# Kernel tuning notes

Hardware: AMD Instinct MI355X
Metric: run time of the kernel (lower is better)

The kernel has to match this reference:

```python
"""One-layer hybrid decoder trunk: parallel sliding-window GQA (with sinks) and HGRN2 branches, merged by per-channel sigmoid gates.

Inputs:
  x          (BATCH, SEQ, D_MODEL) float32 residual stream
  positions  (BATCH, SEQ) int32 token positions (rotary)
  per-layer parameters stacked on a leading DEPTH axis, plus a trunk-level
  HGRN2 lower-bound table (DEPTH + 1, HGRN_FORGET_WIDTH) and a final norm gain.
Output:
  (BATCH, SEQ, D_MODEL) final-RMSNorm'd residual stream.
"""
import jax, jax.numpy as jnp
from jax import lax
import numpy as np

D_MODEL = 2048
BATCH = 2
SEQ = 16384
DEPTH = 1

ATTN_HEADS = 16
ATTN_KV_HEADS = 4
ATTN_HEAD_DIM = 64
ATTN_GROUP = ATTN_HEADS // ATTN_KV_HEADS
ATTN_WIDTH = ATTN_HEADS * ATTN_HEAD_DIM
KV_WIDTH = ATTN_KV_HEADS * ATTN_HEAD_DIM
WINDOW = 128
ATTN_BLOCK = 128
ROPE_THETA = 10000.0

HGRN_WIDTH = D_MODEL // 2
HGRN_EXPAND = 128
HGRN_HEADS = HGRN_WIDTH // HGRN_EXPAND
HGRN_KEY_DIM = HGRN_EXPAND
HGRN_VALUE_DIM = HGRN_WIDTH // HGRN_HEADS
HGRN_FORGET_WIDTH = HGRN_HEADS * HGRN_KEY_DIM
HGRN_CHUNK = 64

NORM_EPS = 1e-6

IN_SPLITS = (
    ATTN_WIDTH,
    KV_WIDTH,
    KV_WIDTH,
    ATTN_WIDTH,
    HGRN_FORGET_WIDTH,
    HGRN_FORGET_WIDTH,
    HGRN_WIDTH,
    HGRN_WIDTH,
    D_MODEL,
    D_MODEL,
)
IN_WIDTH = int(sum(IN_SPLITS))
SPLIT_POINTS = tuple(int(s) for s in np.cumsum(IN_SPLITS)[:-1])


def rms_norm(x, gain):
    xf = x.astype(jnp.float32)
    y = xf * lax.rsqrt(jnp.mean(xf * xf, axis=-1, keepdims=True) + NORM_EPS)
    return (y * gain.astype(jnp.float32)).astype(x.dtype)


def rotary(x, positions):
    half = x.shape[-1] // 2
    inv_freq = ROPE_THETA ** (-jnp.arange(half, dtype=jnp.float32) / half)
    ang = positions.astype(jnp.float32)[..., None] * inv_freq
    cos = jnp.cos(ang)[:, :, None, :]
    sin = jnp.sin(ang)[:, :, None, :]
    xf = x.astype(jnp.float32)
    x1, x2 = xf[..., :half], xf[..., half:]
    return jnp.concatenate([x1 * cos - x2 * sin, x2 * cos + x1 * sin], axis=-1).astype(x.dtype)


def sliding_window_attention(q, k, v, sinks):
    B, T = q.shape[0], q.shape[1]
    nb = T // ATTN_BLOCK
    qb = q.reshape(B, nb, ATTN_BLOCK, ATTN_KV_HEADS, ATTN_GROUP, ATTN_HEAD_DIM)

    def with_prev(a):
        ab = a.reshape(B, nb, ATTN_BLOCK, ATTN_KV_HEADS, ATTN_HEAD_DIM)
        prev = jnp.pad(ab[:, :-1], ((0, 0), (1, 0), (0, 0), (0, 0), (0, 0)))
        return jnp.concatenate([prev, ab], axis=2)

    kb, vb = with_prev(k), with_prev(v)
    scores = jnp.einsum('bnqhgd,bnkhd->bnhgqk', qb, kb).astype(jnp.float32) * (ATTN_HEAD_DIM ** -0.5)
    q_pos = jnp.arange(ATTN_BLOCK)[:, None] + ATTN_BLOCK
    k_pos = jnp.arange(2 * ATTN_BLOCK)[None, :]
    rel = q_pos - k_pos
    band = (rel >= 0) & (rel < WINDOW)
    has_prev = (jnp.arange(nb) > 0)[:, None, None] | (k_pos >= ATTN_BLOCK)[None]
    mask = band[None] & has_prev
    scores = jnp.where(mask[None, :, None, None], scores, -jnp.inf)
    sink = jnp.broadcast_to(
        sinks.astype(jnp.float32).reshape(1, 1, ATTN_KV_HEADS, ATTN_GROUP, 1, 1),
        scores.shape[:-1] + (1,))
    probs = jax.nn.softmax(jnp.concatenate([scores, sink], axis=-1), axis=-1)[..., :-1]
    out = jnp.einsum('bnhgqk,bnkhd->bnqhgd', probs.astype(v.dtype), vb)
    return out.reshape(B, T, ATTN_WIDTH)


def hgrn2_chunked(q, k, v, log_f):
    B, T, H, dk = q.shape
    dv = v.shape[-1]
    nc = T // HGRN_CHUNK

    def to_chunks(a):
        return a.reshape(B, nc, HGRN_CHUNK, H, a.shape[-1]).transpose(1, 0, 2, 3, 4)

    qc, kc, vc = to_chunks(q), to_chunks(k), to_chunks(v)
    bc = jnp.cumsum(to_chunks(log_f), axis=2)
    causal = jnp.tril(jnp.ones((HGRN_CHUNK, HGRN_CHUNK), dtype=bool))[None, :, :, None, None]

    def step(S, inp):
        qt, kt, vt, bt = inp
        diff = bt[:, :, None] - bt[:, None, :]
        decay = jnp.exp(jnp.where(causal, diff, -jnp.inf))
        scores = jnp.einsum('bthd,bshd,btshd->bhts', qt, kt, decay)
        o_intra = jnp.einsum('bhts,bshv->bthv', scores, vt)
        o_inter = jnp.einsum('bthd,bhdv->bthv', qt * jnp.exp(bt), S)
        b_last = bt[:, -1]
        k_dec = kt * jnp.exp(b_last[:, None] - bt)
        S_new = jnp.exp(b_last)[..., None] * S + jnp.einsum('bshd,bshv->bhdv', k_dec, vt)
        return S_new, o_intra + o_inter

    S0 = jnp.zeros((B, H, dk, dv), dtype=jnp.float32)
    _, o = lax.scan(step, S0, (qc, kc, vc, bc))
    return o.transpose(1, 0, 2, 3, 4).reshape(B, T, H, dv)


def setup_inputs(seed: int = 0) -> dict:
    key = jax.random.key(seed)
    ks = jax.random.split(key, 11)
    f32 = jnp.float32
    x = jax.random.normal(ks[0], (BATCH, SEQ, D_MODEL), f32)
    positions = jnp.broadcast_to(jnp.arange(SEQ, dtype=jnp.int32), (BATCH, SEQ))
    norm_gain = 1.0 + 0.02 * jax.random.normal(ks[1], (DEPTH, D_MODEL), f32)
    w_in = jax.random.normal(ks[2], (DEPTH, D_MODEL, IN_WIDTH), f32) * D_MODEL ** -0.5
    attn_sinks = 0.5 * jax.random.normal(ks[3], (DEPTH, ATTN_HEADS), f32)
    hgrn_lower_bounds = 0.1 * jax.random.normal(ks[4], (DEPTH + 1, HGRN_FORGET_WIDTH), f32)
    hgrn_norm_gain = 1.0 + 0.02 * jax.random.normal(ks[5], (DEPTH, HGRN_HEADS, HGRN_VALUE_DIM), f32)
    w_attn_out = jax.random.normal(ks[6], (DEPTH, ATTN_WIDTH, D_MODEL), f32) * ATTN_WIDTH ** -0.5
    w_hgrn_out = jax.random.normal(ks[7], (DEPTH, HGRN_WIDTH, D_MODEL), f32) * HGRN_WIDTH ** -0.5
    w_o = jax.random.normal(ks[8], (DEPTH, D_MODEL, D_MODEL), f32) * D_MODEL ** -0.5
    final_norm_gain = 1.0 + 0.02 * jax.random.normal(ks[9], (D_MODEL,), f32)
    return {"x": x, "positions": positions, "norm_gain": norm_gain, "w_in": w_in,
            "attn_sinks": attn_sinks, "hgrn_lower_bounds": hgrn_lower_bounds,
            "hgrn_norm_gain": hgrn_norm_gain, "w_attn_out": w_attn_out,
            "w_hgrn_out": w_hgrn_out, "w_o": w_o, "final_norm_gain": final_norm_gain}


def reference(x, positions, norm_gain, w_in, attn_sinks, hgrn_lower_bounds, hgrn_norm_gain,
              w_attn_out, w_hgrn_out, w_o, final_norm_gain):
    B, T = x.shape[0], x.shape[1]
    lower_bounds = jnp.cumsum(jax.nn.softmax(hgrn_lower_bounds.astype(jnp.float32), axis=0), axis=0)
    for l in range(DEPTH):
        h = rms_norm(x, norm_gain[l])
        proj = h @ w_in[l]
        (aq, ak, av, a_gate, hq, hf, hi, h_gate, m_attn, m_hgrn) = jnp.split(proj, SPLIT_POINTS, axis=-1)

        aq = rotary(aq.reshape(B, T, ATTN_HEADS, ATTN_HEAD_DIM), positions)
        ak = rotary(ak.reshape(B, T, ATTN_KV_HEADS, ATTN_HEAD_DIM), positions)
        av = av.reshape(B, T, ATTN_KV_HEADS, ATTN_HEAD_DIM)
        attn = sliding_window_attention(aq, ak, av, attn_sinks[l])
        y_attn = (attn * jax.nn.silu(a_gate)) @ w_attn_out[l]

        lb = lower_bounds[l]
        hf32 = hf.astype(jnp.float32)
        forget = lb + (1.0 - lb) * jax.nn.sigmoid(hf32)
        log_f = jnp.log(forget)
        k_in = (1.0 - lb) * jax.nn.sigmoid(-hf32)
        q_r = jax.nn.silu(hq.astype(jnp.float32)) * (HGRN_KEY_DIM ** -0.5)
        heads_k = (B, T, HGRN_HEADS, HGRN_KEY_DIM)
        o = hgrn2_chunked(q_r.reshape(heads_k), k_in.reshape(heads_k),
                          hi.astype(jnp.float32).reshape(B, T, HGRN_HEADS, HGRN_VALUE_DIM),
                          log_f.reshape(heads_k))
        o = rms_norm(o, hgrn_norm_gain[l]).reshape(B, T, HGRN_WIDTH).astype(x.dtype)
        y_hgrn = (o * jax.nn.silu(h_gate)) @ w_hgrn_out[l]

        merged = jax.nn.sigmoid(m_attn) * y_attn + jax.nn.sigmoid(m_hgrn) * y_hgrn
        x = x + merged @ w_o[l]
    return rms_norm(x, final_norm_gain)
```

## Files before the change

kernel.hip:

```cpp
#include <hip/hip_runtime.h>
#include <hip/hip_cooperative_groups.h>
#include <cstdio>
namespace cg = cooperative_groups;

#define LAS __attribute__((address_space(3)))
typedef unsigned short bf16_t;
typedef short bf16x8 __attribute__((ext_vector_type(8)));
typedef float f32x4 __attribute__((ext_vector_type(4)));
typedef float f32x2 __attribute__((ext_vector_type(2)));
typedef unsigned u32x4 __attribute__((ext_vector_type(4)));
typedef unsigned u32x2 __attribute__((ext_vector_type(2)));

constexpr int NB = 2, NT = 16384, NTOK = NB * NT, DM = 2048, INW = 10752;
constexpr int OQ = 0, OKK = 1024, OV = 1280, OAG = 1536, OHQ = 2560, OHF = 3584, OHI = 4608, OHG = 5632, OMA = 6656, OMH = 8704;
constexpr int NCHUNK = NT / 64;
constexpr int NHU = NB * 8 * NCHUNK;
constexpr int NAU = NB * (NT / 128) * 4;

constexpr size_t WS_HA = 0;
constexpr size_t WS_WIN = WS_HA + (size_t)NTOK * DM * 2;
constexpr size_t WS_WAO = WS_WIN + (size_t)INW * DM * 2;
constexpr size_t WS_WHO = WS_WAO + (size_t)DM * 1024 * 2;
constexpr size_t WS_WO = WS_WHO + (size_t)DM * 1024 * 2;
constexpr size_t WS_PROJ = WS_WO + (size_t)DM * DM * 2;
// ... 239 lines not shown
    const int tid = threadIdx.x, wid = tid >> 6, lane = tid & 63;
    bf16_t* hA = (bf16_t*)(p.ws + WS_HA);
    for (int r = blockIdx.x * 8 + wid; r < NTOK; r += gridDim.x * 8) {
        const f32x4* xr = (const f32x4*)(p.x + (size_t)r * DM);
        f32x4 v[8]; float ss = 0.f;
#pragma unroll
        for (int i = 0; i < 8; ++i) { v[i] = xr[lane + 64 * i]; ss += v[i][0] * v[i][0] + v[i][1] * v[i][1] + v[i][2] * v[i][2] + v[i][3] * v[i][3]; }
        ss = wave_sum(ss);
        const float rstd = rsqrtf(ss * (1.0f / DM) + 1e-6f);
#pragma unroll
        for (int i = 0; i < 8; ++i) { const f32x4 g = ((const f32x4*)p.norm_gain)[lane + 64 * i];
            u32x2 w; w.x = cvt_pk_bf16(v[i][0] * rstd * g[0], v[i][1] * rstd * g[1]); w.y = cvt_pk_bf16(v[i][2] * rstd * g[2], v[i][3] * rstd * g[3]);
            *(u32x2*)(hA + (size_t)r * DM + (lane + 64 * i) * 4) = w; }
    }
    constexpr int T_IN = (DM / 64) * (INW / 64), T_AO = (1024 / 64) * (DM / 64), T_WO = (DM / 64) * (DM / 64);
    for (int t = blockIdx.x * 8 + wid; t < T_IN + 2 * T_AO + T_WO; t += gridDim.x * 8) {
        if (t < T_IN) transpose_tile_wave(p.w_in, DM, INW, (bf16_t*)(p.ws + WS_WIN), t, lane);
        else if (t < T_IN + T_AO) transpose_tile_wave(p.w_ao, 1024, DM, (bf16_t*)(p.ws + WS_WAO), t - T_IN, lane);
        else if (t < T_IN + 2 * T_AO) transpose_tile_wave(p.w_ho, 1024, DM, (bf16_t*)(p.ws + WS_WHO), t - T_IN - T_AO, lane);
        else transpose_tile_wave(p.w_o, DM, DM, (bf16_t*)(p.ws + WS_WO), t - T_IN - 2 * T_AO, lane);
    }
    f32x2* rope = (f32x2*)(p.ws + WS_ROPE);
    for (int idx = blockIdx.x * 512 + tid; idx < NTOK * 32; idx += gridDim.x * 512) {
        const int tok = idx >> 5, i = idx & 31;
        const float ang = (float)p.pos[tok] * c_inv_freq[i];
        const double a = (double)ang; const double kq = rint(a * 0.63661977236758134308);
        const double r = fma(-kq, 1.5707963267948966192, a) - kq * 6.123233995736766e-17;
        const double r2 = r * r;
        double sn = r2 * (-1.0 / 39916800.0) + (1.0 / 362880.0); sn = sn * r2 - (1.0 / 5040.0); sn = sn * r2 + (1.0 / 120.0); sn = sn * r2 - (1.0 / 6.0); sn = sn * r2 * r + r;
        double cs = r2 * (1.0 / 479001600.0) - (1.0 / 3628800.0); cs = cs * r2 + (1.0 / 40320.0); cs = cs * r2 - (1.0 / 720.0); cs = cs * r2 + (1.0 / 24.0); cs = cs * r2 - 0.5; cs = cs * r2 + 1.0;
        const int q = ((int)(long long)kq) & 3;
        const double c_ = (q == 0) ? cs : (q == 1) ? -sn : (q == 2) ? -cs : sn;
        const double s_ = (q == 0) ? sn : (q == 1) ? cs : (q == 2) ? -sn : -cs;
        f32x2 o; o.x = (float)c_; o.y = (float)s_; rope[idx] = o;
    }
}

constexpr int KS_STRIDE = 72;
constexpr int VT_STRIDE = 264;
__device__ __forceinline__ void attn_unit(const Params& p, unsigned char* shm, int unit) {
    const bf16_t* proj = (const bf16_t*)(p.ws + WS_PROJ);
    const f32x2* rope = (const f32x2*)(p.ws + WS_ROPE);
    bf16_t* Aatt = (bf16_t*)(p.ws + WS_AATT);
    bf16_t* Ks = (bf16_t*)shm;
    bf16_t* Vt = (bf16_t*)(shm + 256 * KS_STRIDE * 2);
    const int tid = threadIdx.x, wid = tid >> 6, lane = tid & 63, fr = lane & 15, fq = lane >> 4;
    const int kvh = unit & 3, blk = unit >> 2, n = blk & 127, b = blk >> 7;
    const int tq0 = b * NT + n * 128;
    const int tk0 = tq0 - 128;
    {
        const int key = tid & 255, hc = tid >> 8; const bool valid = (n > 0) || (key >= 128);
        u32x4 o1a = {0, 0, 0, 0}, o1b = {0, 0, 0, 0}, o2a = {0, 0, 0, 0}, o2b = {0, 0, 0, 0};
        if (valid) {
            const size_t tok = (size_t)(tk0 + key);
            const bf16_t* kp = proj + tok * INW + OKK + kvh * 64 + hc * 16;
            const u32x4 x1a = *(const u32x4*)kp, x1b = *(const u32x4*)(kp + 8), x2a = *(const u32x4*)(kp + 32), x2b = *(const u32x4*)(kp + 40);
            const f32x4* rp = (const f32x4*)(rope + tok * 32 + hc * 16);
            unsigned x1[8] = {x1a.x, x1a.y, x1a.z, x1a.w, x1b.x, x1b.y, x1b.z, x1b.w};
            unsigned x2[8] = {x2a.x, x2a.y, x2a.z, x2a.w, x2b.x, x2b.y, x2b.z, x2b.w};
            unsigned r1[8], r2[8];
#pragma unroll
            for (int i = 0; i < 8; ++i) { const f32x4 cs = rp[i];
                const float a0 = bflo(x1[i]), a1 = bfhi(x1[i]), b0 = bflo(x2[i]), b1 = bfhi(x2[i]);
                r1[i] = cvt_pk_bf16(a0 * cs[0] - b0 * cs[1], a1 * cs[2] - b1 * cs[3]);
                r2[i] = cvt_pk_bf16(b0 * cs[0] + a0 * cs[1], b1 * cs[2] + a1 * cs[3]); }
            o1a = (u32x4){r1[0], r1[1], r1[2], r1[3]}; o1b = (u32x4){r1[4], r1[5], r1[6], r1[7]};
            o2a = (u32x4){r2[0], r2[1], r2[2], r2[3]}; o2b = (u32x4){r2[4], r2[5], r2[6], r2[7]};
        }
        bf16_t* kd = Ks + key * KS_STRIDE + hc * 16;
        *(u32x4*)kd = o1a; *(u32x4*)(kd + 8) = o1b; *(u32x4*)(kd + 32) = o2a; *(u32x4*)(kd + 40) = o2b;
    }
    {
        const int kp = tid & 127, dc = tid >> 7; const bool valid = (n > 0) || (kp >= 64);
        u32x4 va0 = {0, 0, 0, 0}, va1 = {0, 0, 0, 0}, vb0 = {0, 0, 0, 0}, vb1 = {0, 0, 0, 0};
        if (valid) {
            const bf16_t* vp = proj + (size_t)(tk0 + 2 * kp) * INW + OV + kvh * 64 + dc * 16;
            va0 = *(const u32x4*)vp; va1 = *(const u32x4*)(vp + 8); vb0 = *(const u32x4*)(vp + INW); vb1 = *(const u32x4*)(vp + INW + 8);
        }
        const unsigned a[8] = {va0.x, va0.y, va0.z, va0.w, va1.x, va1.y, va1.z, va1.w};
        const unsigned c[8] = {vb0.x, vb0.y, vb0.z, vb0.w, vb1.x, vb1.y, vb1.z, vb1.w};
        unsigned* vd = (unsigned*)(Vt + (dc * 16) * VT_STRIDE + 2 * kp);
#pragma unroll
        for (int i = 0; i < 8; ++i) {
            vd[(2 * i) * (VT_STRIDE / 2)] = (a[i] & 0xffffu) | (c[i] << 16);
            vd[(2 * i + 1) * (VT_STRIDE / 2)] = (a[i] >> 16) | (c[i] & 0xffff0000u);
        }
    }
    __syncthreads();
    const int g = wid >> 1, hq = kvh * 4 + g;
    const float sink = p.sinks[hq];
    for (int qi = 0; qi < 4; ++qi) {
        const int qt = (wid & 1) * 4 + qi, iq = qt * 16 + fr; const size_t tq = (size_t)(tq0 + iq);
        bf16x8 qf0, qf1;
        {
            const bf16_t* qp = proj + tq * INW + OQ + hq * 64 + fq * 8;
            const u32x4 x1 = *(const u32x4*)qp, x2 = *(const u32x4*)(qp + 32);
            const f32x4* rp = (const f32x4*)(rope + tq * 32 + fq * 8);
            const unsigned a[4] = {x1.x, x1.y, x1.z, x1.w}, c[4] = {x2.x, x2.y, x2.z, x2.w}; unsigned r1[4], r2[4];
#pragma unroll
            for (int i = 0; i < 4; ++i) { const f32x4 cs = rp[i];
                const float a0 = bflo(a[i]) * 0.125f, a1 = bfhi(a[i]) * 0.125f, b0 = bflo(c[i]) * 0.125f, b1 = bfhi(c[i]) * 0.125f;
                r1[i] = cvt_pk_bf16(a0 * cs[0] - b0 * cs[1], a1 * cs[2] - b1 * cs[3]);
                r2[i] = cvt_pk_bf16(b0 * cs[0] + a0 * cs[1], b1 * cs[2] + a1 * cs[3]); }
            qf0 = mk8(r1[0], r1[1], r1[2], r1[3]); qf1 = mk8(r2[0], r2[1], r2[2], r2[3]);
        }
        f32x4 s[9];
#pragma unroll
        for (int k9 = 0; k9 < 9; ++k9) {
            const bf16_t* kr = Ks + ((qt + k9) * 16 + fr) * KS_STRIDE + fq * 8;
            const bf16x8 a0 = *(const bf16x8*)kr, a1 = *(const bf16x8*)(kr + 32);
            f32x4 z = {0.f, 0.f, 0.f, 0.f};
            z = __builtin_amdgcn_mfma_f32_16x16x32_bf16(a0, qf0, z, 0, 0, 0);
            s[k9] = __builtin_amdgcn_mfma_f32_16x16x32_bf16(a1, qf1, z, 0, 0, 0);
        }
        float mx = sink;
#pragma unroll
        for (int k9 = 0; k9 < 9; ++k9)
#pragma unroll
            for (int j = 0; j < 4; ++j) { const int jw = (qt + k9) * 16 + fq * 4 + j;
                const bool vis = (jw > iq) && (jw <= iq + 128) && (n > 0 || jw >= 128);
                s[k9][j] = vis ? s[k9][j] : -INFINITY; mx = fmaxf(mx, s[k9][j]); }
        mx = fmaxf(mx, __shfl_xor(mx, 16)); mx = fmaxf(mx, __shfl_xor(mx, 32));
        float l = 0.f;
#pragma unroll
        for (int k9 = 0; k9 < 9; ++k9)
#pragma unroll
            for (int j = 0; j < 4; ++j) { const float e = __expf(s[k9][j] - mx); s[k9][j] = e; l += e; }
        l += __shfl_xor(l, 16); l += __shfl_xor(l, 32);
        l += __expf(sink - mx);
        const float inv_l = 1.0f / l;
        bf16x8 pf[5];
#pragma unroll
        for (int pp = 0; pp < 4; ++pp) pf[pp] = mk8(cvt_pk_bf16(s[2 * pp][0], s[2 * pp][1]), cvt_pk_bf16(s[2 * pp][2], s[2 * pp][3]), cvt_pk_bf16(s[2 * pp + 1][0], s[2 * pp + 1][1]), cvt_pk_bf16(s[2 * pp + 1][2], s[2 * pp + 1][3]));
        pf[4] = mk8(cvt_pk_bf16(s[8][0], s[8][1]), cvt_pk_bf16(s[8][2], s[8][3]), 0u, 0u);
        f32x4 o[4];
#pragma unroll
        for (int nt = 0; nt < 4; ++nt) { o[nt] = (f32x4){0.f, 0.f, 0.f, 0.f};
            const bf16_t* vr = Vt + (nt * 16 + fr) * VT_STRIDE + fq * 4;
#pragma unroll
            for (int pp = 0; pp < 5; ++pp) { const int kta = qt + 2 * pp, ktb = (kta + 1 > 15) ? 15 : kta + 1;
                const u32x2 lo = *(const u32x2*)(vr + kta * 16), hi = *(const u32x2*)(vr + ktb * 16);
                o[nt] = __builtin_amdgcn_mfma_f32_16x16x32_bf16(mk8(lo.x, lo.y, hi.x, hi.y), pf[pp], o[nt], 0, 0, 0); } }
#pragma unroll
        for (int nt = 0; nt < 4; ++nt) { const int col = hq * 64 + nt * 16 + fq * 4;
            const u32x2 gt = *(const u32x2*)(proj + tq * INW + OAG + col);
            u32x2 w; w.x = cvt_pk_bf16(o[nt][0] * inv_l * bflo(gt.x), o[nt][1] * inv_l * bfhi(gt.x)); w.y = cvt_pk_bf16(o[nt][2] * inv_l * bflo(gt.y), o[nt][3] * inv_l * bfhi(gt.y));
            *(u32x2*)(Aatt + tq * 1024 + col) = w; }
    }
    __syncthreads();
}

constexpr int H_STRIDE64 = 72;
constexpr int H_STRIDE128 = 136;
struct HgrnCol { float lf_prefix[16]; float kk[16]; };
__device__ __forceinline__ void hgrn_gates(const Params& p, const bf16_t* proj, size_t r0, int h, int d, int seg, float (&bp)[16], float (&kk)[16]) {
    const int col = h * 128 + d;
    const float a0 = p.lbt[col], a1 = p.lbt[1024 + col];
    const float lb = fast_rcp(1.0f + __expf(a1 - a0));
    float run = 0.f;
#pragma unroll
    for (int i = 0; i < 16; ++i) {
        const float hf = bf2f(proj[(r0 + seg * 16 + i) * INW + OHF + col]);
        const float e = __expf(-hf), inv = fast_rcp(1.0f + e);
        const float f = lb + (1.0f - lb) * inv;
        kk[i] = (1.0f - lb) * e * inv;
        run += __logf(f); bp[i] = run;
    }
}

__device__ __forceinline__ void hgrn_local_unit(const Params& p, unsigned char* shm, int u) {
    const bf16_t* proj = (const bf16_t*)(p.ws + WS_PROJ);
    float* UT = p.out + (size_t)u * 16384; float* dtot = (float*)(p.ws + WS_DTOT) + (size_t)u * 128;
    bf16_t* KdT = (bf16_t*)shm;
    bf16_t* Vt = (bf16_t*)(shm + 128 * H_STRIDE64 * 2);
    float* segsum = (float*)(shm + 2 * 128 * H_STRIDE64 * 2);
    const int tid = threadIdx.x, wid = tid >> 6, lane = tid & 63, fr = lane & 15, fq = lane >> 4;
    const int c = u & 255, sq = u >> 8, h = sq & 7, b = sq >> 3; const size_t r0 = (size_t)b * NT + (size_t)c * 64;
    const int d = tid & 127, seg = tid >> 7;
    float bp[16], kk[16];
    hgrn_gates(p, proj, r0, h, d, seg, bp, kk);
    segsum[seg * 128 + d] = bp[15];
    { unsigned w[8];
#pragma unroll
      for (int i = 0; i < 8; ++i) { const unsigned lo = proj[(r0 + seg * 16 + 2 * i) * INW + OHI + h * 128 + d], hi = proj[(r0 + seg * 16 + 2 * i + 1) * INW + OHI + h * 128 + d]; w[i] = lo | (hi << 16); }
      bf16_t* vd = Vt + d * H_STRIDE64 + seg * 16; *(u32x4*)vd = (u32x4){w[0], w[1], w[2], w[3]}; *(u32x4*)(vd + 8) = (u32x4){w[4], w[5], w[6], w[7]}; }
    __syncthreads();
    float off = 0.f, btot = 0.f;
#pragma unroll
    for (int s2 = 0; s2 < 4; ++s2) { const float v = segsum[s2 * 128 + d]; btot += v; if (s2 < seg) off += v; }
    { unsigned w[8];
#pragma unroll
      for (int i = 0; i < 8; ++i) { const float k0 = kk[2 * i] * __expf(btot - (off + bp[2 * i])), k1 = kk[2 * i + 1] * __expf(btot - (off + bp[2 * i + 1])); w[i] = cvt_pk_bf16(k0, k1); }
      bf16_t* kd = KdT + d * H_STRIDE64 + seg * 16; *(u32x4*)kd = (u32x4){w[0], w[1], w[2], w[3]}; *(u32x4*)(kd + 8) = (u32x4){w[4], w[5], w[6], w[7]}; }
    if (seg == 0) dtot[d] = __expf(btot);
    __syncthreads();
    f32x4 acc[8];
#pragma unroll
    for (int vt = 0; vt < 8; ++vt) acc[vt] = (f32x4){0.f, 0.f, 0.f, 0.f};
#pragma unroll
    for (int ks = 0; ks < 2; ++ks) { const bf16x8 a = *(const bf16x8*)(KdT + (16 * wid + fr) * H_STRIDE64 + ks * 32 + fq * 8);
#pragma unroll
        for (int vt = 0; vt < 8; ++vt) { const bf16x8 bv = *(const bf16x8*)(Vt + (16 * vt + fr) * H_STRIDE64 + ks * 32 + fq * 8);
            acc[vt] = __builtin_amdgcn_mfma_f32_16x16x32_bf16(a, bv, acc[vt], 0, 0, 0); } }
#pragma unroll
    for (int vt = 0; vt < 8; ++vt) *(f32x4*)(UT + (size_t)(16 * vt + fr) * 128 + 16 * wid + fq * 4) = acc[vt];
    __syncthreads();
}

__device__ __forceinline__ void hgrn_scan(const Params& p) {
    const float* dtot = (const float*)(p.ws + WS_DTOT);
    for (int gidx = blockIdx.x * 512 + threadIdx.x; gidx < 16 * 8192; gidx += gridDim.x * 512) {
        const int sq = gidx >> 13, e = (gidx & 8191) * 2, d = e & 127;
        float* base = p.out + (size_t)sq * 256 * 16384 + e; const float* db = dtot + (size_t)sq * 256 * 128 + d;
        f32x2 S = {0.f, 0.f};
        for (int c0 = 0; c0 < 256; c0 += 8) {
            f32x2 U[8], D[8];
#pragma unroll
            for (int i = 0; i < 8; ++i) { U[i] = *(const f32x2*)(base + (size_t)(c0 + i) * 16384); D[i] = *(const f32x2*)(db + (size_t)(c0 + i) * 128); }
#pragma unroll
            for (int i = 0; i < 8; ++i) { *(f32x2*)(base + (size_t)(c0 + i) * 16384) = S; S = D[i] * S + U[i]; }
        }
    }
}

__device__ __forceinline__ void hgrn_out_unit(const Params& p, unsigned char* shm, int u) {
    const bf16_t* proj = (const bf16_t*)(p.ws + WS_PROJ);
    const float* ST = p.out + (size_t)u * 16384;
    bf16_t* Ahg = (bf16_t*)(p.ws + WS_AHGR);
    bf16_t* Qs = (bf16_t*)shm;
    bf16_t* Ks2 = (bf16_t*)(shm + 64 * H_STRIDE128 * 2);
    bf16_t* Vt = (bf16_t*)(shm + 2 * 64 * H_STRIDE128 * 2);
    bf16_t* St = (bf16_t*)(shm + 2 * 64 * H_STRIDE128 * 2 + 128 * H_STRIDE64 * 2);
    float* segsum = (float*)(shm + 2 * 64 * H_STRIDE128 * 2 + 128 * H_STRIDE64 * 2 + 128 * H_STRIDE128 * 2);
    float* eref = segsum + 512;
    float* part = eref + 128;
    const int tid = threadIdx.x, wid = tid >> 6, lane = tid & 63, fr = lane & 15, fq = lane >> 4;
    const int c = u & 255, sq = u >> 8, h = sq & 7, b = sq >> 3; const size_t r0 = (size_t)b * NT + (size_t)c * 64;
    const int d = tid & 127, seg = tid >> 7;
    f32x4 sv[8];
#pragma unroll
    for (int i = 0; i < 8; ++i) sv[i] = *(const f32x4*)(ST + (size_t)(tid + 512 * i) * 4);
    float bp[16], kk[16];
    hgrn_gates(p, proj, r0, h, d, seg, bp, kk);
    segsum[seg * 128 + d] = bp[15];
    { unsigned w[8];
#pragma unroll
      for (int i = 0; i < 8; ++i) { const unsigned lo = proj[(r0 + seg * 16 + 2 * i) * INW + OHI + h * 128 + d], hi = proj[(r0 + seg * 16 + 2 * i + 1) * INW + OHI + h * 128 + d]; w[i] = lo | (hi << 16); }
      bf16_t* vd = Vt + d * H_STRIDE64 + seg * 16; *(u32x4*)vd = (u32x4){w[0], w[1], w[2], w[3]}; *(u32x4*)(vd + 8) = (u32x4){w[4], w[5], w[6], w[7]}; }
    __syncthreads();
    float off = 0.f;
#pragma unroll
    for (int s2 = 0; s2 < 4; ++s2) { const float v = segsum[s2 * 128 + d]; if (s2 < seg) off += v; }
    const float bref = segsum[d] + segsum[128 + d];
    if (seg == 0) eref[d] = __expf(bref);
#pragma unroll
    for (int i = 0; i < 16; ++i) { const float bb = off + bp[i] - bref; const int t = seg * 16 + i;
        const float qv = bf2f(proj[(r0 + t) * INW + OHQ + h * 128 + d]);
        const unsigned qk = cvt_pk_bf16(qv * __expf(bb), kk[i] * __expf(-bb));
        Qs[t * H_STRIDE128 + d] = (bf16_t)(qk & 0xffffu); Ks2[t * H_STRIDE128 + d] = (bf16_t)(qk >> 16); }
    __syncthreads();
#pragma unroll
    for (int i = 0; i < 8; ++i) { const int idx = tid + 512 * i, v = idx >> 5, d4 = (idx & 31) * 4;
        const f32x4 er = *(const f32x4*)(eref + d4);
        u32x2 w; w.x = cvt_pk_bf16(sv[i][0] * er[0], sv[i][1] * er[1]); w.y = cvt_pk_bf16(sv[i][2] * er[2], sv[i][3] * er[3]);
        *(u32x2*)(St + v * H_STRIDE128 + d4) = w; }
    __syncthreads();
    const int tt = wid & 3, vh = wid >> 2;
    bf16x8 bq[4];
#pragma unroll
    for (int ks = 0; ks < 4; ++ks) bq[ks] = *(const bf16x8*)(Qs + (16 * tt + fr) * H_STRIDE128 + ks * 32 + fq * 8);
    f32x4 pa[4];
#pragma unroll
    for (int st = 0; st < 4; ++st) { pa[st] = (f32x4){0.f, 0.f, 0.f, 0.f};
        if (st <= tt) {
#pragma unroll
            for (int ks = 0; ks < 4; ++ks) { const bf16x8 a = *(const bf16x8*)(Ks2 + (16 * st + fr) * H_STRIDE128 + ks * 32 + fq * 8);
                pa[st] = __builtin_amdgcn_mfma_f32_16x16x32_bf16(a, bq[ks], pa[st], 0, 0, 0); }
#pragma unroll
            for (int j = 0; j < 4; ++j) { const int s_ = 16 * st + fq * 4 + j, t_ = 16 * tt + fr; pa[st][j] = (s_ <= t_) ? pa[st][j] : 0.f; }
        } }
    bf16x8 pf[2];
#pragma unroll
    for (int pp = 0; pp < 2; ++pp) pf[pp] = mk8(cvt_pk_bf16(pa[2 * pp][0], pa[2 * pp][1]), cvt_pk_bf16(pa[2 * pp][2], pa[2 * pp][3]), cvt_pk_bf16(pa[2 * pp + 1][0], pa[2 * pp + 1][1]), cvt_pk_bf16(pa[2 * pp + 1][2], pa[2 * pp + 1][3]));
    f32x4 o[4]; float ss = 0.f;
#pragma unroll
    for (int vt = 0; vt < 4; ++vt) { const int vrow = 16 * (vh * 4 + vt) + fr; o[vt] = (f32x4){0.f, 0.f, 0.f, 0.f};
#pragma unroll
        for (int pp = 0; pp < 2; ++pp) { const u32x2 lo = *(const u32x2*)(Vt + vrow * H_STRIDE64 + (2 * pp) * 16 + fq * 4), hi = *(const u32x2*)(Vt + vrow * H_STRIDE64 + (2 * pp + 1) * 16 + fq * 4);
            o[vt] = __builtin_amdgcn_mfma_f32_16x16x32_bf16(mk8(lo.x, lo.y, hi.x, hi.y), pf[pp], o[vt], 0, 0, 0); }
#pragma unroll
        for (int ks = 0; ks < 4; ++ks) { const bf16x8 a = *(const bf16x8*)(St + vrow * H_STRIDE128 + ks * 32 + fq * 8);
            o[vt] = __builtin_amdgcn_mfma_f32_16x16x32_bf16(a, bq[ks], o[vt], 0, 0, 0); }
        ss += o[vt][0] * o[vt][0] + o[vt][1] * o[vt][1] + o[vt][2] * o[vt][2] + o[vt][3] * o[vt][3]; }
    ss += __shfl_xor(ss, 16); ss += __shfl_xor(ss, 32);
    if (fq == 0) part[vh * 64 + 16 * tt + fr] = ss;
    __syncthreads();
    const float tot = part[16 * tt + fr] + part[64 + 16 * tt + fr];
    const float rstd = rsqrtf(tot * (1.0f / 128.0f) + 1e-6f);
    const size_t r = r0 + 16 * tt + fr;
#pragma unroll
    for (int vt = 0; vt < 4; ++vt) { const int col = h * 128 + 16 * (vh * 4 + vt) + fq * 4;
        const f32x4 gn = *(const f32x4*)(p.hgain + col);
        const u32x2 gt = *(const u32x2*)(proj + r * INW + OHG + col);
        u32x2 w; w.x = cvt_pk_bf16(o[vt][0] * rstd * gn[0] * bflo(gt.x), o[vt][1] * rstd * gn[1] * bfhi(gt.x)); w.y = cvt_pk_bf16(o[vt][2] * rstd * gn[2] * bflo(gt.y), o[vt][3] * rstd * gn[3] * bfhi(gt.y));
        *(u32x2*)(Ahg + r * 1024 + col) = w; }
    __syncthreads();
}

__device__ __forceinline__ void phase_final(const Params& p) {
    const int tid = threadIdx.x, wid = tid >> 6, lane = tid & 63;
    const float* rss = (const float*)(p.ws + WS_RSS);
    const bf16_t* xn = (const bf16_t*)(p.ws + WS_AATT);
    for (int r = blockIdx.x * 8 + wid; r < NTOK; r += gridDim.x * 8) {
        u32x4 xv[4];
#pragma unroll
        for (int i = 0; i < 4; ++i) xv[i] = *(const u32x4*)(xn + (size_t)r * DM + (lane + 64 * i) * 8);
        float ss = (lane < 32) ? rss[(size_t)r * 32 + lane] : 0.f;
        ss = wave_sum(ss);
        const float rstd = rsqrtf(ss * (1.0f / DM) + 1e-6f);
        float* orow = p.out + (size_t)r * DM;
#pragma unroll
        for (int i = 0; i < 4; ++i) { const int c0 = (lane + 64 * i) * 8;
            const f32x4 g0 = *(const f32x4*)(p.fgain + c0), g1 = *(const f32x4*)(p.fgain + c0 + 4);
            f32x4 a, b; a[0] = bflo(xv[i].x) * rstd * g0[0]; a[1] = bfhi(xv[i].x) * rstd * g0[1]; a[2] = bflo(xv[i].y) * rstd * g0[2]; a[3] = bfhi(xv[i].y) * rstd * g0[3];
            b[0] = bflo(xv[i].z) * rstd * g1[0]; b[1] = bfhi(xv[i].z) * rstd * g1[1]; b[2] = bflo(xv[i].w) * rstd * g1[2]; b[3] = bfhi(xv[i].w) * rstd * g1[3];
            *(f32x4*)(orow + c0) = a; *(f32x4*)(orow + c0 + 4) = b; }
    }
}

#define REP1 1
#define REP2 1
#define REP4 1
#define REP5 1
#define REP6 1
__global__ void __launch_bounds__(512, 2) fwd_megakernel(Params p) {
    extern __shared__ __attribute__((aligned(16))) unsigned char shm[];
    cg::grid_group grid = cg::this_grid();
    const int G = (int)gridDim.x, c = (int)blockIdx.x;
    phase_prep(p, shm);
    grid.sync();
    { pg8::Gemm g; g.A0 = (const bf16_t*)(p.ws + WS_HA); g.B0 = (const bf16_t*)(p.ws + WS_WIN); g.A1 = g.A0; g.B1 = g.B0; g.M = NTOK; g.N = INW; g.K = DM;
      pg8::StaticOrder S; S.init(NTOK, INW, G, c, 0, REP1); EpiProj E; E.O = (bf16_t*)(p.ws + WS_PROJ);
      pg8::gemm_phase<EpiProj>((LAS unsigned char*)shm, g, S, E); }
    grid.sync();
    for (int rep = 0; rep < REP2; ++rep) {
    for (int u = c; u < NAU; u += G) attn_unit(p, shm, u);
    for (int u = c; u < NHU; u += G) hgrn_local_unit(p, shm, u); }
    grid.sync();
    hgrn_scan(p);
    grid.sync();
    for (int rep = 0; rep < REP4; ++rep) for (int u = c; u < NHU; u += G) hgrn_out_unit(p, shm, u);
    grid.sync();
    { pg8::Gemm g; g.A0 = (const bf16_t*)(p.ws + WS_AATT); g.B0 = (const bf16_t*)(p.ws + WS_WAO); g.A1 = (const bf16_t*)(p.ws + WS_AHGR); g.B1 = (const bf16_t*)(p.ws + WS_WHO); g.M = NTOK; g.N = DM; g.K = 1024;
      pg8::StaticOrder S; S.init(NTOK, DM, G, c, 1, REP5); EpiMerge E; E.proj = (const bf16_t*)(p.ws + WS_PROJ); E.O = (bf16_t*)(p.ws + WS_HA);
      pg8::gemm_phase<EpiMerge>((LAS unsigned char*)shm, g, S, E); }
    grid.sync();
    { pg8::Gemm g; g.A0 = (const bf16_t*)(p.ws + WS_HA); g.B0 = (const bf16_t*)(p.ws + WS_WO); g.A1 = g.A0; g.B1 = g.B0; g.M = NTOK; g.N = DM; g.K = DM;
      pg8::StaticOrder S; S.init(NTOK, DM, G, c, 0, REP6); EpiResid E; E.X = p.x; E.O = (bf16_t*)(p.ws + WS_AATT); E.rss = (float*)(p.ws + WS_RSS);
      pg8::gemm_phase<EpiResid>((LAS unsigned char*)shm, g, S, E); }
    grid.sync();
    phase_final(p);
}

extern "C" void kernel_launch(void* const* d_in, const int* in_sizes, int n_in, void* d_out, int out_size, void* d_ws, size_t ws_size, hipStream_t stream) {
    constexpr size_t kDynLds = pg8::STAGE_BYTES;
    static int grid_blocks = 0;
    if (grid_blocks == 0) {
        if (ws_size < WS_END) { fprintf(stderr, "kernel_launch: workspace too small: %zu < %zu\n", ws_size, (size_t)WS_END); grid_blocks = -1; return; }
        int dev = 0, cus = 0, per_cu = 0;
        (void)hipGetDevice(&dev);
        (void)hipDeviceGetAttribute(&cus, hipDeviceAttributeMultiprocessorCount, dev);
        if (hipFuncSetAttribute((const void*)fwd_megakernel, hipFuncAttributeMaxDynamicSharedMemorySize, (int)kDynLds) != hipSuccess) { fprintf(stderr, "kernel_launch: hipFuncSetAttribute failed\n"); grid_blocks = -1; return; }
        if (hipOccupancyMaxActiveBlocksPerMultiprocessor(&per_cu, (const void*)fwd_megakernel, 512, kDynLds) != hipSuccess || per_cu < 1) { fprintf(stderr, "kernel_launch: occupancy query failed (%d)\n", per_cu); (void)hipGetLastError(); grid_blocks = -1; return; }
        if (per_cu > 1) per_cu = 1;
        grid_blocks = cus * per_cu;
    }
    if (grid_blocks < 0) return;
    Params p{};
    p.x = (const float*)d_in[0]; p.pos = (const int*)d_in[1]; p.norm_gain = (const float*)d_in[2]; p.w_in = (const float*)d_in[3]; p.sinks = (const float*)d_in[4];
    p.lbt = (const float*)d_in[5]; p.hgain = (const float*)d_in[6]; p.w_ao = (const float*)d_in[7]; p.w_ho = (const float*)d_in[8]; p.w_o = (const float*)d_in[9];
    p.fgain = (const float*)d_in[10]; p.out = (float*)d_out; p.ws = (unsigned char*)d_ws;
    void* args[] = {&p};
    hipError_t e = hipLaunchCooperativeKernel((const void*)fwd_megakernel, dim3(grid_blocks), dim3(512), args, kDynLds, stream);
    if (e != hipSuccess) fprintf(stderr, "cooperative launch failed: %s (grid %d)\n", hipGetErrorString(e), grid_blocks);
}
```

Measured before the change: 3.084 ms.

## Process four HGRN2 chunks per work unit, carrying state in registers

```diff
diff --git a/kernel.hip b/kernel.hip
--- a/kernel.hip
+++ b/kernel.hip
@@ -415,20 +415,30 @@
 
 constexpr int H_STRIDE64 = 72;
 constexpr int H_STRIDE128 = 136;
-struct HgrnCol { float lf_prefix[16]; float kk[16]; };
-__device__ __forceinline__ void hgrn_gates(const Params& p, const bf16_t* proj, size_t r0, int h, int d, int seg, float (&bp)[16], float (&kk)[16]) {
-    const int col = h * 128 + d;
-    const float a0 = p.lbt[col], a1 = p.lbt[1024 + col];
-    const float lb = fast_rcp(1.0f + __expf(a1 - a0));
+constexpr int NSC = NT / 256;
+constexpr int NSU = NB * 8 * NSC;
+struct HgrnRaw { unsigned hf[16]; unsigned hi[16]; };
+__device__ __forceinline__ void hgrn_load_raw(const bf16_t* proj, size_t rc, int h, int d, int seg, HgrnRaw& R) {
+    const bf16_t* bp = proj + (rc + seg * 16) * INW + h * 128 + d;
+#pragma unroll
+    for (int i = 0; i < 16; ++i) { R.hf[i] = bp[(size_t)i * INW + OHF]; R.hi[i] = bp[(size_t)i * INW + OHI]; }
+}
+__device__ __forceinline__ void hgrn_gates(const HgrnRaw& R, float lb, float (&bp)[16], float (&kk)[16]) {
     float run = 0.f;
 #pragma unroll
     for (int i = 0; i < 16; ++i) {
-        const float hf = bf2f(proj[(r0 + seg * 16 + i) * INW + OHF + col]);
+        const float hf = __uint_as_float(R.hf[i] << 16);
         const float e = __expf(-hf), inv = fast_rcp(1.0f + e);
         const float f = lb + (1.0f - lb) * inv;
         kk[i] = (1.0f - lb) * e * inv;
         run += __logf(f); bp[i] = run;
     }
+}
+__device__ __forceinline__ void hgrn_store_vt(const HgrnRaw& R, bf16_t* Vt, int d, int seg) {
+    unsigned w[8];
+#pragma unroll
+    for (int i = 0; i < 8; ++i) w[i] = R.hi[2 * i] | (R.hi[2 * i + 1] << 16);
+    bf16_t* vd = Vt + d * H_STRIDE64 + seg * 16; *(u32x4*)vd = (u32x4){w[0], w[1], w[2], w[3]}; *(u32x4*)(vd + 8) = (u32x4){w[4], w[5], w[6], w[7]};
 }
 
 __device__ __forceinline__ void hgrn_local_unit(const Params& p, unsigned char* shm, int u) {
@@ -437,46 +447,56 @@
     bf16_t* KdT = (bf16_t*)shm;
     bf16_t* Vt = (bf16_t*)(shm + 128 * H_STRIDE64 * 2);
     float* segsum = (float*)(shm + 2 * 128 * H_STRIDE64 * 2);
+    float* dsh = segsum + 512;
     const int tid = threadIdx.x, wid = tid >> 6, lane = tid & 63, fr = lane & 15, fq = lane >> 4;
-    const int c = u & 255, sq = u >> 8, h = sq & 7, b = sq >> 3; const size_t r0 = (size_t)b * NT + (size_t)c * 64;
+    const int sc = u & 63, sq = u >> 6, h = sq & 7, b = sq >> 3; const size_t r0 = (size_t)b * NT + (size_t)sc * 256;
     const int d = tid & 127, seg = tid >> 7;
-    float bp[16], kk[16];
-    hgrn_gates(p, proj, r0, h, d, seg, bp, kk);
-    segsum[seg * 128 + d] = bp[15];
-    { unsigned w[8];
-#pragma unroll
-      for (int i = 0; i < 8; ++i) { const unsigned lo = proj[(r0 + seg * 16 + 2 * i) * INW + OHI + h * 128 + d], hi = proj[(r0 + seg * 16 + 2 * i + 1) * INW + OHI + h * 128 + d]; w[i] = lo | (hi << 16); }
-      bf16_t* vd = Vt + d * H_STRIDE64 + seg * 16; *(u32x4*)vd = (u32x4){w[0], w[1], w[2], w[3]}; *(u32x4*)(vd + 8) = (u32x4){w[4], w[5], w[6], w[7]}; }
-    __syncthreads();
-    float off = 0.f, btot = 0.f;
-#pragma unroll
-    for (int s2 = 0; s2 < 4; ++s2) { const float v = segsum[s2 * 128 + d]; btot += v; if (s2 < seg) off += v; }
-    { unsigned w[8];
-#pragma unroll
-      for (int i = 0; i < 8; ++i) { const float k0 = kk[2 * i] * __expf(btot - (off + bp[2 * i])), k1 = kk[2 * i + 1] * __expf(btot - (off + bp[2 * i + 1])); w[i] = cvt_pk_bf16(k0, k1); }
-      bf16_t* kd = KdT + d * H_STRIDE64 + seg * 16; *(u32x4*)kd = (u32x4){w[0], w[1], w[2], w[3]}; *(u32x4*)(kd + 8) = (u32x4){w[4], w[5], w[6], w[7]}; }
-    if (seg == 0) dtot[d] = __expf(btot);
-    __syncthreads();
+    const float lb = fast_rcp(1.0f + __expf(p.lbt[1024 + h * 128 + d] - p.lbt[h * 128 + d]));
     f32x4 acc[8];
 #pragma unroll
     for (int vt = 0; vt < 8; ++vt) acc[vt] = (f32x4){0.f, 0.f, 0.f, 0.f};
-#pragma unroll
-    for (int ks = 0; ks < 2; ++ks) { const bf16x8 a = *(const bf16x8*)(KdT + (16 * wid + fr) * H_STRIDE64 + ks * 32 + fq * 8);
-#pragma unroll
-        for (int vt = 0; vt < 8; ++vt) { const bf16x8 bv = *(const bf16x8*)(Vt + (16 * vt + fr) * H_STRIDE64 + ks * 32 + fq * 8);
-            acc[vt] = __builtin_amdgcn_mfma_f32_16x16x32_bf16(a, bv, acc[vt], 0, 0, 0); } }
+    float bsum = 0.f;
+    HgrnRaw R; hgrn_load_raw(proj, r0, h, d, seg, R);
+#pragma unroll 1
+    for (int cc = 0; cc < 4; ++cc) {
+        float bp[16], kk[16];
+        hgrn_gates(R, lb, bp, kk);
+        segsum[seg * 128 + d] = bp[15];
+        hgrn_store_vt(R, Vt, d, seg);
+        if (cc < 3) hgrn_load_raw(proj, r0 + (size_t)(cc + 1) * 64, h, d, seg, R);
+        __syncthreads();
+        float off = 0.f, btot = 0.f;
+#pragma unroll
+        for (int s2 = 0; s2 < 4; ++s2) { const float v = segsum[s2 * 128 + d]; btot += v; if (s2 < seg) off += v; }
+        { unsigned w[8];
+#pragma unroll
+          for (int i = 0; i < 8; ++i) { const float k0 = kk[2 * i] * __expf(btot - (off + bp[2 * i])), k1 = kk[2 * i + 1] * __expf(btot - (off + bp[2 * i + 1])); w[i] = cvt_pk_bf16(k0, k1); }
+          bf16_t* kd = KdT + d * H_STRIDE64 + seg * 16; *(u32x4*)kd = (u32x4){w[0], w[1], w[2], w[3]}; *(u32x4*)(kd + 8) = (u32x4){w[4], w[5], w[6], w[7]}; }
+        if (seg == 0) dsh[d] = __expf(btot);
+        bsum += btot;
+        __syncthreads();
+        const f32x4 dv = *(const f32x4*)(dsh + 16 * wid + fq * 4);
+#pragma unroll
+        for (int vt = 0; vt < 8; ++vt) acc[vt] *= dv;
+#pragma unroll
+        for (int ks = 0; ks < 2; ++ks) { const bf16x8 a = *(const bf16x8*)(KdT + (16 * wid + fr) * H_STRIDE64 + ks * 32 + fq * 8);
+#pragma unroll
+            for (int vt = 0; vt < 8; ++vt) { const bf16x8 bv = *(const bf16x8*)(Vt + (16 * vt + fr) * H_STRIDE64 + ks * 32 + fq * 8);
+                acc[vt] = __builtin_amdgcn_mfma_f32_16x16x32_bf16(a, bv, acc[vt], 0, 0, 0); } }
+        __syncthreads();
+    }
 #pragma unroll
     for (int vt = 0; vt < 8; ++vt) *(f32x4*)(UT + (size_t)(16 * vt + fr) * 128 + 16 * wid + fq * 4) = acc[vt];
-    __syncthreads();
+    if (seg == 0) dtot[d] = __expf(bsum);
 }
 
 __device__ __forceinline__ void hgrn_scan(const Params& p) {
     const float* dtot = (const float*)(p.ws + WS_DTOT);
     for (int gidx = blockIdx.x * 512 + threadIdx.x; gidx < 16 * 8192; gidx += gridDim.x * 512) {
         const int sq = gidx >> 13, e = (gidx & 8191) * 2, d = e & 127;
-        float* base = p.out + (size_t)sq * 256 * 16384 + e; const float* db = dtot + (size_t)sq * 256 * 128 + d;
+        float* base = p.out + (size_t)sq * NSC * 16384 + e; const float* db = dtot + (size_t)sq * NSC * 128 + d;
         f32x2 S = {0.f, 0.f};
-        for (int c0 = 0; c0 < 256; c0 += 8) {
+        for (int c0 = 0; c0 < NSC; c0 += 8) {
             f32x2 U[8], D[8];
 #pragma unroll
             for (int i = 0; i < 8; ++i) { U[i] = *(const f32x2*)(base + (size_t)(c0 + i) * 16384); D[i] = *(const f32x2*)(db + (size_t)(c0 + i) * 128); }
@@ -491,83 +511,110 @@
     const float* ST = p.out + (size_t)u * 16384;
     bf16_t* Ahg = (bf16_t*)(p.ws + WS_AHGR);
     bf16_t* Qs = (bf16_t*)shm;
-    bf16_t* Ks2 = (bf16_t*)(shm + 64 * H_STRIDE128 * 2);
-    bf16_t* Vt = (bf16_t*)(shm + 2 * 64 * H_STRIDE128 * 2);
-    bf16_t* St = (bf16_t*)(shm + 2 * 64 * H_STRIDE128 * 2 + 128 * H_STRIDE64 * 2);
-    float* segsum = (float*)(shm + 2 * 64 * H_STRIDE128 * 2 + 128 * H_STRIDE64 * 2 + 128 * H_STRIDE128 * 2);
+    bf16_t* Ks2 = (bf16_t*)(shm + 17408);
+    bf16_t* Vt = (bf16_t*)(shm + 34816);
+    bf16_t* KdT = (bf16_t*)(shm + 53248);
+    bf16_t* St = (bf16_t*)(shm + 71680);
+    float* segsum = (float*)(shm + 106496);
     float* eref = segsum + 512;
-    float* part = eref + 128;
+    float* dsh = eref + 128;
+    float* part = dsh + 128;
     const int tid = threadIdx.x, wid = tid >> 6, lane = tid & 63, fr = lane & 15, fq = lane >> 4;
-    const int c = u & 255, sq = u >> 8, h = sq & 7, b = sq >> 3; const size_t r0 = (size_t)b * NT + (size_t)c * 64;
+    const int sc = u & 63, sq = u >> 6, h = sq & 7, b = sq >> 3; const size_t r0 = (size_t)b * NT + (size_t)sc * 256;
     const int d = tid & 127, seg = tid >> 7;
-    f32x4 sv[8];
-#pragma unroll
-    for (int i = 0; i < 8; ++i) sv[i] = *(const f32x4*)(ST + (size_t)(tid + 512 * i) * 4);
-    float bp[16], kk[16];
-    hgrn_gates(p, proj, r0, h, d, seg, bp, kk);
-    segsum[seg * 128 + d] = bp[15];
-    { unsigned w[8];
-#pragma unroll
-      for (int i = 0; i < 8; ++i) { const unsigned lo = proj[(r0 + seg * 16 + 2 * i) * INW + OHI + h * 128 + d], hi = proj[(r0 + seg * 16 + 2 * i + 1) * INW + OHI + h * 128 + d]; w[i] = lo | (hi << 16); }
-      bf16_t* vd = Vt + d * H_STRIDE64 + seg * 16; *(u32x4*)vd = (u32x4){w[0], w[1], w[2], w[3]}; *(u32x4*)(vd + 8) = (u32x4){w[4], w[5], w[6], w[7]}; }
-    __syncthreads();
-    float off = 0.f;
-#pragma unroll
-    for (int s2 = 0; s2 < 4; ++s2) { const float v = segsum[s2 * 128 + d]; if (s2 < seg) off += v; }
-    const float bref = segsum[d] + segsum[128 + d];
-    if (seg == 0) eref[d] = __expf(bref);
-#pragma unroll
-    for (int i = 0; i < 16; ++i) { const float bb = off + bp[i] - bref; const int t = seg * 16 + i;
-        const float qv = bf2f(proj[(r0 + t) * INW + OHQ + h * 128 + d]);
-        const unsigned qk = cvt_pk_bf16(qv * __expf(bb), kk[i] * __expf(-bb));
-        Qs[t * H_STRIDE128 + d] = (bf16_t)(qk & 0xffffu); Ks2[t * H_STRIDE128 + d] = (bf16_t)(qk >> 16); }
-    __syncthreads();
-#pragma unroll
-    for (int i = 0; i < 8; ++i) { const int idx = tid + 512 * i, v = idx >> 5, d4 = (idx & 31) * 4;
-        const f32x4 er = *(const f32x4*)(eref + d4);
-        u32x2 w; w.x = cvt_pk_bf16(sv[i][0] * er[0], sv[i][1] * er[1]); w.y = cvt_pk_bf16(sv[i][2] * er[2], sv[i][3] * er[3]);
-        *(u32x2*)(St + v * H_STRIDE128 + d4) = w; }
-    __syncthreads();
     const int tt = wid & 3, vh = wid >> 2;
-    bf16x8 bq[4];
-#pragma unroll
-    for (int ks = 0; ks < 4; ++ks) bq[ks] = *(const bf16x8*)(Qs + (16 * tt + fr) * H_STRIDE128 + ks * 32 + fq * 8);
-    f32x4 pa[4];
-#pragma unroll
-    for (int st = 0; st < 4; ++st) { pa[st] = (f32x4){0.f, 0.f, 0.f, 0.f};
-        if (st <= tt) {
-#pragma unroll
-            for (int ks = 0; ks < 4; ++ks) { const bf16x8 a = *(const bf16x8*)(Ks2 + (16 * st + fr) * H_STRIDE128 + ks * 32 + fq * 8);
-                pa[st] = __builtin_amdgcn_mfma_f32_16x16x32_bf16(a, bq[ks], pa[st], 0, 0, 0); }
-#pragma unroll
-            for (int j = 0; j < 4; ++j) { const int s_ = 16 * st + fq * 4 + j, t_ = 16 * tt + fr; pa[st][j] = (s_ <= t_) ? pa[st][j] : 0.f; }
-        } }
-    bf16x8 pf[2];
-#pragma unroll
-    for (int pp = 0; pp < 2; ++pp) pf[pp] = mk8(cvt_pk_bf16(pa[2 * pp][0], pa[2 * pp][1]), cvt_pk_bf16(pa[2 * pp][2], pa[2 * pp][3]), cvt_pk_bf16(pa[2 * pp + 1][0], pa[2 * pp + 1][1]), cvt_pk_bf16(pa[2 * pp + 1][2], pa[2 * pp + 1][3]));
-    f32x4 o[4]; float ss = 0.f;
-#pragma unroll
-    for (int vt = 0; vt < 4; ++vt) { const int vrow = 16 * (vh * 4 + vt) + fr; o[vt] = (f32x4){0.f, 0.f, 0.f, 0.f};
-#pragma unroll
-        for (int pp = 0; pp < 2; ++pp) { const u32x2 lo = *(const u32x2*)(Vt + vrow * H_STRIDE64 + (2 * pp) * 16 + fq * 4), hi = *(const u32x2*)(Vt + vrow * H_STRIDE64 + (2 * pp + 1) * 16 + fq * 4);
-            o[vt] = __builtin_amdgcn_mfma_f32_16x16x32_bf16(mk8(lo.x, lo.y, hi.x, hi.y), pf[pp], o[vt], 0, 0, 0); }
-#pragma unroll
-        for (int ks = 0; ks < 4; ++ks) { const bf16x8 a = *(const bf16x8*)(St + vrow * H_STRIDE128 + ks * 32 + fq * 8);
-            o[vt] = __builtin_amdgcn_mfma_f32_16x16x32_bf16(a, bq[ks], o[vt], 0, 0, 0); }
-        ss += o[vt][0] * o[vt][0] + o[vt][1] * o[vt][1] + o[vt][2] * o[vt][2] + o[vt][3] * o[vt][3]; }
-    ss += __shfl_xor(ss, 16); ss += __shfl_xor(ss, 32);
-    if (fq == 0) part[vh * 64 + 16 * tt + fr] = ss;
-    __syncthreads();
-    const float tot = part[16 * tt + fr] + part[64 + 16 * tt + fr];
-    const float rstd = rsqrtf(tot * (1.0f / 128.0f) + 1e-6f);
-    const size_t r = r0 + 16 * tt + fr;
-#pragma unroll
-    for (int vt = 0; vt < 4; ++vt) { const int col = h * 128 + 16 * (vh * 4 + vt) + fq * 4;
-        const f32x4 gn = *(const f32x4*)(p.hgain + col);
-        const u32x2 gt = *(const u32x2*)(proj + r * INW + OHG + col);
-        u32x2 w; w.x = cvt_pk_bf16(o[vt][0] * rstd * gn[0] * bflo(gt.x), o[vt][1] * rstd * gn[1] * bfhi(gt.x)); w.y = cvt_pk_bf16(o[vt][2] * rstd * gn[2] * bflo(gt.y), o[vt][3] * rstd * gn[3] * bfhi(gt.y));
-        *(u32x2*)(Ahg + r * 1024 + col) = w; }
-    __syncthreads();
+    const float lb = fast_rcp(1.0f + __expf(p.lbt[1024 + h * 128 + d] - p.lbt[h * 128 + d]));
+    f32x4 acc[8];
+#pragma unroll
+    for (int vt = 0; vt < 8; ++vt) acc[vt] = *(const f32x4*)(ST + (size_t)(16 * vt + fr) * 128 + 16 * wid + fq * 4);
+    f32x4 gn[4];
+#pragma unroll
+    for (int vt = 0; vt < 4; ++vt) gn[vt] = *(const f32x4*)(p.hgain + h * 128 + 16 * (vh * 4 + vt) + fq * 4);
+    HgrnRaw R; hgrn_load_raw(proj, r0, h, d, seg, R);
+    unsigned hq[16];
+#pragma unroll
+    for (int i = 0; i < 16; ++i) hq[i] = proj[(r0 + seg * 16 + i) * INW + OHQ + h * 128 + d];
+#pragma unroll 1
+    for (int cc = 0; cc < 4; ++cc) {
+        const size_t rc = r0 + (size_t)cc * 64;
+        float bp[16], kk[16];
+        hgrn_gates(R, lb, bp, kk);
+        segsum[seg * 128 + d] = bp[15];
+        hgrn_store_vt(R, Vt, d, seg);
+        __syncthreads();
+        float off = 0.f, btot = 0.f;
+#pragma unroll
+        for (int s2 = 0; s2 < 4; ++s2) { const float v = segsum[s2 * 128 + d]; btot += v; if (s2 < seg) off += v; }
+        const float bref = segsum[d] + segsum[128 + d];
+        if (seg == 0) { eref[d] = __expf(bref); dsh[d] = __expf(btot); }
+        { unsigned w[8];
+#pragma unroll
+          for (int i = 0; i < 8; ++i) { const float k0 = kk[2 * i] * __expf(btot - (off + bp[2 * i])), k1 = kk[2 * i + 1] * __expf(btot - (off + bp[2 * i + 1])); w[i] = cvt_pk_bf16(k0, k1); }
+          bf16_t* kd = KdT + d * H_STRIDE64 + seg * 16; *(u32x4*)kd = (u32x4){w[0], w[1], w[2], w[3]}; *(u32x4*)(kd + 8) = (u32x4){w[4], w[5], w[6], w[7]}; }
+#pragma unroll
+        for (int i = 0; i < 16; ++i) { const float bb = off + bp[i] - bref; const int t = seg * 16 + i;
+            const float qv = __uint_as_float(hq[i] << 16);
+            const unsigned qk = cvt_pk_bf16(qv * __expf(bb), kk[i] * __expf(-bb));
+            Qs[t * H_STRIDE128 + d] = (bf16_t)(qk & 0xffffu); Ks2[t * H_STRIDE128 + d] = (bf16_t)(qk >> 16); }
+        if (cc < 3) { hgrn_load_raw(proj, rc + 64, h, d, seg, R);
+#pragma unroll
+            for (int i = 0; i < 16; ++i) hq[i] = proj[(rc + 64 + seg * 16 + i) * INW + OHQ + h * 128 + d]; }
+        const size_t r = rc + 16 * tt + fr;
+        u32x2 gt[4];
+#pragma unroll
+        for (int vt = 0; vt < 4; ++vt) gt[vt] = *(const u32x2*)(proj + r * INW + OHG + h * 128 + 16 * (vh * 4 + vt) + fq * 4);
+        __syncthreads();
+        { const f32x4 er = *(const f32x4*)(eref + 16 * wid + fq * 4);
+#pragma unroll
+          for (int vt = 0; vt < 8; ++vt) { const f32x4 sv = acc[vt] * er; u32x2 w; w.x = cvt_pk_bf16(sv[0], sv[1]); w.y = cvt_pk_bf16(sv[2], sv[3]);
+              *(u32x2*)(St + (16 * vt + fr) * H_STRIDE128 + 16 * wid + fq * 4) = w; } }
+        __syncthreads();
+        bf16x8 bq[4];
+#pragma unroll
+        for (int ks = 0; ks < 4; ++ks) bq[ks] = *(const bf16x8*)(Qs + (16 * tt + fr) * H_STRIDE128 + ks * 32 + fq * 8);
+        f32x4 pa[4];
+#pragma unroll
+        for (int st = 0; st < 4; ++st) { pa[st] = (f32x4){0.f, 0.f, 0.f, 0.f};
+            if (st <= tt) {
+#pragma unroll
+                for (int ks = 0; ks < 4; ++ks) { const bf16x8 a = *(const bf16x8*)(Ks2 + (16 * st + fr) * H_STRIDE128 + ks * 32 + fq * 8);
+                    pa[st] = __builtin_amdgcn_mfma_f32_16x16x32_bf16(a, bq[ks], pa[st], 0, 0, 0); }
+#pragma unroll
+                for (int j = 0; j < 4; ++j) { const int s_ = 16 * st + fq * 4 + j, t_ = 16 * tt + fr; pa[st][j] = (s_ <= t_) ? pa[st][j] : 0.f; }
+            } }
+        bf16x8 pf[2];
+#pragma unroll
+        for (int pp = 0; pp < 2; ++pp) pf[pp] = mk8(cvt_pk_bf16(pa[2 * pp][0], pa[2 * pp][1]), cvt_pk_bf16(pa[2 * pp][2], pa[2 * pp][3]), cvt_pk_bf16(pa[2 * pp + 1][0], pa[2 * pp + 1][1]), cvt_pk_bf16(pa[2 * pp + 1][2], pa[2 * pp + 1][3]));
+        f32x4 o[4]; float ss = 0.f;
+#pragma unroll
+        for (int vt = 0; vt < 4; ++vt) { const int vrow = 16 * (vh * 4 + vt) + fr; o[vt] = (f32x4){0.f, 0.f, 0.f, 0.f};
+#pragma unroll
+            for (int pp = 0; pp < 2; ++pp) { const u32x2 lo = *(const u32x2*)(Vt + vrow * H_STRIDE64 + (2 * pp) * 16 + fq * 4), hi = *(const u32x2*)(Vt + vrow * H_STRIDE64 + (2 * pp + 1) * 16 + fq * 4);
+                o[vt] = __builtin_amdgcn_mfma_f32_16x16x32_bf16(mk8(lo.x, lo.y, hi.x, hi.y), pf[pp], o[vt], 0, 0, 0); }
+#pragma unroll
+            for (int ks = 0; ks < 4; ++ks) { const bf16x8 a = *(const bf16x8*)(St + vrow * H_STRIDE128 + ks * 32 + fq * 8);
+                o[vt] = __builtin_amdgcn_mfma_f32_16x16x32_bf16(a, bq[ks], o[vt], 0, 0, 0); }
+            ss += o[vt][0] * o[vt][0] + o[vt][1] * o[vt][1] + o[vt][2] * o[vt][2] + o[vt][3] * o[vt][3]; }
+        ss += __shfl_xor(ss, 16); ss += __shfl_xor(ss, 32);
+        if (fq == 0) part[vh * 64 + 16 * tt + fr] = ss;
+        if (cc < 3) {
+            const f32x4 dv = *(const f32x4*)(dsh + 16 * wid + fq * 4);
+#pragma unroll
+            for (int vt = 0; vt < 8; ++vt) acc[vt] *= dv;
+#pragma unroll
+            for (int ks = 0; ks < 2; ++ks) { const bf16x8 a = *(const bf16x8*)(KdT + (16 * wid + fr) * H_STRIDE64 + ks * 32 + fq * 8);
+#pragma unroll
+                for (int vt = 0; vt < 8; ++vt) { const bf16x8 bv = *(const bf16x8*)(Vt + (16 * vt + fr) * H_STRIDE64 + ks * 32 + fq * 8);
+                    acc[vt] = __builtin_amdgcn_mfma_f32_16x16x32_bf16(a, bv, acc[vt], 0, 0, 0); } }
+        }
+        __syncthreads();
+        const float tot = part[16 * tt + fr] + part[64 + 16 * tt + fr];
+        const float rstd = rsqrtf(tot * (1.0f / 128.0f) + 1e-6f);
+#pragma unroll
+        for (int vt = 0; vt < 4; ++vt) { const int col = h * 128 + 16 * (vh * 4 + vt) + fq * 4;
+            u32x2 w; w.x = cvt_pk_bf16(o[vt][0] * rstd * gn[vt][0] * bflo(gt[vt].x), o[vt][1] * rstd * gn[vt][1] * bfhi(gt[vt].x)); w.y = cvt_pk_bf16(o[vt][2] * rstd * gn[vt][2] * bflo(gt[vt].y), o[vt][3] * rstd * gn[vt][3] * bfhi(gt[vt].y));
+            *(u32x2*)(Ahg + r * 1024 + col) = w; }
+    }
 }
 
 __device__ __forceinline__ void phase_final(const Params& p) {
@@ -608,11 +655,11 @@
     grid.sync();
     for (int rep = 0; rep < REP2; ++rep) {
     for (int u = c; u < NAU; u += G) attn_unit(p, shm, u);
-    for (int u = c; u < NHU; u += G) hgrn_local_unit(p, shm, u); }
+    for (int u = c; u < NSU; u += G) hgrn_local_unit(p, shm, u); }
     grid.sync();
     hgrn_scan(p);
     grid.sync();
-    for (int rep = 0; rep < REP4; ++rep) for (int u = c; u < NHU; u += G) hgrn_out_unit(p, shm, u);
+    for (int rep = 0; rep < REP4; ++rep) for (int u = c; u < NSU; u += G) hgrn_out_unit(p, shm, u);
     grid.sync();
     { pg8::Gemm g; g.A0 = (const bf16_t*)(p.ws + WS_AATT); g.B0 = (const bf16_t*)(p.ws + WS_WAO); g.A1 = (const bf16_t*)(p.ws + WS_AHGR); g.B1 = (const bf16_t*)(p.ws + WS_WHO); g.M = NTOK; g.N = DM; g.K = 1024;
       pg8::StaticOrder S; S.init(NTOK, DM, G, c, 1, REP5); EpiMerge E; E.proj = (const bf16_t*)(p.ws + WS_PROJ); E.O = (bf16_t*)(p.ws + WS_HA);
```

Result: faster. 2.669 ms (-13.5%).
